# Kernel optimization log

Measured on AMD Instinct MI355X. Metric: run time of the kernel, lower is better.

The kernel has to match this reference:

```python
"""Hybrid decoder trunk with parallel head groups (Hymba-style), DEPTH layers.

Each layer: h = RMSNorm(x); one combined input projection h @ w_in whose columns are
partitioned among three head groups (each with its own SiLU gate path):
  A: differential attention (4 heads, ALiBi), dense causal, swept in 128-query blocks
  B: sliding-window (128) grouped-query attention with per-head sinks (8 q heads / 2 kv heads, ALiBi), banded blocks
  C: stick-breaking attention (4 heads, no positional encoding, strictly causal), swept in 128-query blocks
Group outputs are gated by SiLU(gate), concatenated, and mapped by one output projection; x += result.
A final RMSNorm is applied after the last layer.

Inputs: x (BATCH, SEQ, D_MODEL) plus per-layer stacked parameters. Output: (BATCH, SEQ, D_MODEL).
"""
import math
import jax, jax.numpy as jnp
from jax import lax
import numpy as np

D_MODEL = 1024
BATCH = 2
SEQ = 8192
DEPTH = 2

HEAD_DIM = 64
D_MIX = D_MODEL
BLOCK = 128
NORM_EPS = 1e-5
A_HEADS = 4
A_QK_DIM = HEAD_DIM // 2
A_V_DIM = HEAD_DIM
A_WIDTH = A_HEADS * A_V_DIM
B_HEADS = 8
B_KV_HEADS = 2
B_GROUP = B_HEADS // B_KV_HEADS
B_WIDTH = B_HEADS * HEAD_DIM
WINDOW = 128
C_HEADS = 4
C_WIDTH = C_HEADS * HEAD_DIM
N_ALIBI_HEADS = A_HEADS + B_HEADS

SPLITS = (
    A_HEADS * 2 * A_QK_DIM, A_HEADS * 2 * A_QK_DIM, A_WIDTH, A_WIDTH,
    B_WIDTH, B_KV_HEADS * HEAD_DIM, B_KV_HEADS * HEAD_DIM, B_WIDTH,
    C_WIDTH, C_WIDTH, C_WIDTH, C_WIDTH,
)
D_IN = sum(SPLITS)
SPLIT_POINTS = tuple(int(v) for v in np.cumsum(SPLITS)[:-1])


def alibi_slopes():
    s = 2.0 ** (-8.0 * np.arange(1, N_ALIBI_HEADS + 1) / N_ALIBI_HEADS)
    s = s.astype(np.float32)
    return jnp.asarray(s[B_HEADS:]), jnp.asarray(s[:B_HEADS])


def rmsnorm(x, g):
    xf = x.astype(jnp.float32)
    y = xf * lax.rsqrt(jnp.mean(xf * xf, axis=-1, keepdims=True) + NORM_EPS)
    return (y * g.astype(jnp.float32)).astype(x.dtype)


def diff_attention(q, k, v, lam, slopes):
    b, s = q.shape[:2]
    nblk = s // BLOCK
    scale = A_QK_DIM ** -0.5
    kpos = jnp.arange(s)
    qb = q.reshape(b, nblk, BLOCK, A_HEADS, 2, A_QK_DIM).transpose(1, 0, 2, 3, 4, 5)

    def one_block(args):
        qblk, i = args
        qpos = i * BLOCK + jnp.arange(BLOCK)
        sc = jnp.einsum('bqhmd,bkhmd->bhmqk', qblk, k,
                        preferred_element_type=jnp.float32) * scale
        dist = (qpos[:, None] - kpos[None, :]).astype(jnp.float32)
        sc = sc - (slopes[:, None, None, None] * dist)[None]
        sc = jnp.where((dist >= 0)[None, None, None], sc, -jnp.inf)
        p = jax.nn.softmax(sc, axis=-1)
        w = p[:, :, 0] - lam * p[:, :, 1]
        return jnp.einsum('bhqk,bkhd->bqhd', w.astype(v.dtype), v)

    out = lax.map(one_block, (qb, jnp.arange(nblk)))
    return out.transpose(1, 0, 2, 3, 4).reshape(b, s, A_HEADS, A_V_DIM)


def window_attention(q, k, v, sinks, slopes):
    b, s = q.shape[:2]
    nblk = s // BLOCK
    qb = q.reshape(b, nblk, BLOCK, B_KV_HEADS, B_GROUP, HEAD_DIM)

    def banded(t):
        tb = t.reshape(b, nblk, BLOCK, B_KV_HEADS, HEAD_DIM)
        prev = jnp.pad(tb, ((0, 0), (1, 0), (0, 0), (0, 0), (0, 0)))[:, :-1]
        return jnp.concatenate([prev, tb], axis=2)

    kb, vb = banded(k), banded(v)
    sc = jnp.einsum('bnqhgd,bnkhd->bnhgqk', qb, kb,
                    preferred_element_type=jnp.float32) * HEAD_DIM ** -0.5
    qi = jnp.arange(BLOCK)
    kj = jnp.arange(2 * BLOCK) - BLOCK
    dist = qi[:, None] - kj[None, :]
    blk = jnp.arange(nblk)
    valid = ((dist >= 0) & (dist < WINDOW))[None] & \
        ((blk[:, None, None] * BLOCK + kj[None, None, :]) >= 0)
    sl = slopes.reshape(B_KV_HEADS, B_GROUP)
    sc = sc - sl[:, :, None, None] * dist.astype(jnp.float32)
    sc = jnp.where(valid[None, :, None, None], sc, -jnp.inf)
    sink_col = jnp.broadcast_to(
        sinks.reshape(B_KV_HEADS, B_GROUP)[None, None, :, :, None, None].astype(jnp.float32),
        sc.shape[:-1] + (1,))
    p = jax.nn.softmax(jnp.concatenate([sc, sink_col], axis=-1), axis=-1)[..., :-1]
    out = jnp.einsum('bnhgqk,bnkhd->bnqhgd', p.astype(v.dtype), vb)
    return out.reshape(b, s, B_HEADS, HEAD_DIM)


def stick_breaking_attention(q, k, v):
    b, s = q.shape[:2]
    nblk = s // BLOCK
    scale = HEAD_DIM ** -0.5
    kpos = jnp.arange(s)
    qb = q.reshape(b, nblk, BLOCK, C_HEADS, HEAD_DIM).transpose(1, 0, 2, 3, 4)

    def one_block(args):
        qblk, i = args
        qpos = i * BLOCK + jnp.arange(BLOCK)
        z = jnp.einsum('bqhd,bkhd->bhqk', qblk, k,
                       preferred_element_type=jnp.float32) * scale
        past = kpos[None, :] < qpos[:, None]
        log_beta = jax.nn.log_sigmoid(z)
        log_1m_beta = jnp.where(past, jax.nn.log_sigmoid(-z), 0.0)
        tail = lax.cumsum(log_1m_beta, axis=3, reverse=True) - log_1m_beta
        a = jnp.where(past, jnp.exp(log_beta + tail), 0.0)
        return jnp.einsum('bhqk,bkhd->bqhd', a.astype(v.dtype), v)

    out = lax.map(one_block, (qb, jnp.arange(nblk)))
    return out.transpose(1, 0, 2, 3, 4).reshape(b, s, C_HEADS, HEAD_DIM)


def hybrid_layer(x, norm_g, w_in, lq1, lk1, lq2, lk2, subln_g, sinks, w_out, layer_idx):
    b, s, _ = x.shape
    slopes_a, slopes_b = alibi_slopes()
    h = rmsnorm(x, norm_g)
    proj = jnp.einsum('bsd,de->bse', h, w_in)
    (aq, ak, av, ag, bq, bk, bv, bg, cq, ck, cv, cg) = jnp.split(proj, SPLIT_POINTS, axis=-1)

    lambda_init = 0.8 - 0.6 * math.exp(-0.3 * layer_idx)
    lam = (jnp.exp(jnp.sum(lq1.astype(jnp.float32) * lk1.astype(jnp.float32)))
           - jnp.exp(jnp.sum(lq2.astype(jnp.float32) * lk2.astype(jnp.float32)))
           + lambda_init)
    ya = diff_attention(aq.reshape(b, s, A_HEADS, 2, A_QK_DIM),
                        ak.reshape(b, s, A_HEADS, 2, A_QK_DIM),
                        av.reshape(b, s, A_HEADS, A_V_DIM), lam, slopes_a)
    ya = rmsnorm(ya, subln_g) * (1.0 - lambda_init)
    ya = ya.reshape(b, s, A_WIDTH) * jax.nn.silu(ag)

    yb = window_attention(bq.reshape(b, s, B_HEADS, HEAD_DIM),
                          bk.reshape(b, s, B_KV_HEADS, HEAD_DIM),
                          bv.reshape(b, s, B_KV_HEADS, HEAD_DIM), sinks, slopes_b)
    yb = yb.reshape(b, s, B_WIDTH) * jax.nn.silu(bg)

    yc = stick_breaking_attention(cq.reshape(b, s, C_HEADS, HEAD_DIM),
                                  ck.reshape(b, s, C_HEADS, HEAD_DIM),
                                  cv.reshape(b, s, C_HEADS, HEAD_DIM))
    yc = yc.reshape(b, s, C_WIDTH) * jax.nn.silu(cg)

    y = jnp.concatenate([ya, yb, yc], axis=-1)
    return x + jnp.einsum('bse,ed->bsd', y, w_out)


def setup_inputs(seed: int = 0) -> dict:
    key = jax.random.key(seed)
    ks = jax.random.split(key, 12)
    f32 = jnp.float32
    return {
        "x": jax.random.normal(ks[0], (BATCH, SEQ, D_MODEL), f32),
        "norm_g": 1.0 + 0.02 * jax.random.normal(ks[1], (DEPTH, D_MODEL), f32),
        "w_in": jax.random.normal(ks[2], (DEPTH, D_MODEL, D_IN), f32) * D_MODEL ** -0.5,
        "lambda_q1": 0.1 * jax.random.normal(ks[3], (DEPTH, A_QK_DIM), f32),
        "lambda_k1": 0.1 * jax.random.normal(ks[4], (DEPTH, A_QK_DIM), f32),
        "lambda_q2": 0.1 * jax.random.normal(ks[5], (DEPTH, A_QK_DIM), f32),
        "lambda_k2": 0.1 * jax.random.normal(ks[6], (DEPTH, A_QK_DIM), f32),
        "subln_g": 1.0 + 0.02 * jax.random.normal(ks[7], (DEPTH, A_V_DIM), f32),
        "sinks": 0.5 * jax.random.normal(ks[8], (DEPTH, B_HEADS), f32),
        "w_out": jax.random.normal(ks[9], (DEPTH, D_MIX, D_MODEL), f32) * D_MIX ** -0.5,
        "final_g": 1.0 + 0.02 * jax.random.normal(ks[10], (D_MODEL,), f32),
    }


def reference(x, norm_g, w_in, lambda_q1, lambda_k1, lambda_q2, lambda_k2, subln_g, sinks, w_out, final_g):
    for l in range(DEPTH):
        x = hybrid_layer(x, norm_g[l], w_in[l], lambda_q1[l], lambda_k1[l], lambda_q2[l],
                         lambda_k2[l], subln_g[l], sinks[l], w_out[l], l)
    return rmsnorm(x, final_g)
```

## Files before the change

### kernel.hip

```cpp
#include <hip/hip_runtime.h>
#include <hip/hip_cooperative_groups.h>
#include <cstdio>
namespace cg = cooperative_groups;

#define DI __device__ __forceinline__
#define LAS __attribute__((address_space(3)))
typedef unsigned short u16;
typedef __attribute__((ext_vector_type(8))) __bf16 bf16x8;
typedef __attribute__((ext_vector_type(2))) __bf16 bf16x2;
typedef __attribute__((ext_vector_type(16))) float f32x16;
typedef __attribute__((ext_vector_type(2))) float f32x2;
typedef __attribute__((ext_vector_type(4))) unsigned u32x4;
typedef __attribute__((ext_vector_type(2))) unsigned u32x2;
typedef __attribute__((ext_vector_type(4))) float f32x4;

constexpr int SEQ = 8192, NBATCH = 2, DM = 1024, MTOK = NBATCH * SEQ, DIN = 3328, DEPTH = 2, NVH = 10;
constexpr float EPS = 1e-5f, LOG2E = 1.4426950408889634f;
constexpr int LSTR = 72;
constexpr int SMEM_U16 = 8 * 64 * LSTR;
constexpr int N_ITEMS_XCD = 128 + 64 + 64;
#ifndef REP_PREP
#define REP_PREP 1
#endif
#ifndef REP_G0
#define REP_G0 1
#endif
#ifndef REP_ATT
#define REP_ATT 1
#endif
#ifndef REP_LO
#define REP_LO 0
#endif
#ifndef REP_HI
#define REP_HI N_ITEMS_XCD
#endif

struct Params {
  const float *x, *norm_g, *w_in, *lq1, *lk1, *lq2, *lk2, *subln_g, *sinks, *w_out, *final_g;
  float* out;
  u16* wtin;
  u16* wtout;
  u16* xg;
  u16* proj;
  u16* vt;
  u16* y;
  float* ss;
  unsigned* ctr;
  unsigned* bar;
  float* x2;
  size_t never;
};

DI unsigned pk2(float a, float b) {
  f32x2 v = {a, b};
  bf16x2 r = __builtin_convertvector(v, bf16x2);
  return __builtin_bit_cast(unsigned, r);
}
DI uint2 pk4(float a, float b, float c, float d) { uint2 r; r.x = pk2(a, b); r.y = pk2(c, d); return r; }
DI float bflo(unsigned v) { return __uint_as_float(v << 16); }
DI float bfhi(unsigned v) { return __uint_as_float(v & 0xffff0000u); }
DI float ex2(float x) { return __builtin_amdgcn_exp2f(x); }

DI float lg2(float x) { return __builtin_amdgcn_logf(x); }
DI f32x16 mfma(bf16x8 a, bf16x8 b, f32x16 c) { return __builtin_amdgcn_mfma_f32_32x32x16_bf16(a, b, c, 0, 0, 0); }
DI bf16x8 ldsv(const u16* p) { return *(const bf16x8*)p; }
DI float silu(float g) { return g * __builtin_amdgcn_rcpf(1.f + ex2(-g * LOG2E)); }
DI int tid_now(int wv) {
  int t;
  asm volatile("v_mbcnt_lo_u32_b32 %0, -1, 0\n\tv_mbcnt_hi_u32_b32 %0, -1, %0" : "=v"(t));
  return wv * 64 + t;
}
DI float shx(float v, int lane, int o = 32) {
  return __int_as_float(__builtin_amdgcn_ds_bpermute((lane ^ o) << 2, __float_as_int(v)));
}
template <typename T> DI volatile LAS T* lds_fresh(volatile LAS T* q) { asm volatile("" : "+v"(q)); return q; }
DI float wave_sum(float v, int lane) {
#pragma unroll
  for (int o = 32; o >= 1; o >>= 1) v += shx(v, lane, o);
  return v;
}


#define XB_TMO      128
#define XB_XCNT(j)  (256  + 64 * (j))
#define XB_XSUB(j)  (1280 + 64 * (j))
#define XB_XGEN(j)  (2304 + 64 * (j))
#define XB_TOP      3328
#define XB_TOPGEN   3392
#define XCD_BAR_WORDS 3456
#define XB_SPIN_CAP (1u << 18)
DI unsigned xb_ld(unsigned* p) { return __hip_atomic_load(p, __ATOMIC_RELAXED, __HIP_MEMORY_SCOPE_AGENT); }
DI unsigned xb_add(unsigned* p, unsigned v) { return __hip_atomic_fetch_add(p, v, __ATOMIC_RELAXED, __HIP_MEMORY_SCOPE_AGENT); }
DI unsigned xb_xcc_id() { return (unsigned)__builtin_amdgcn_s_getreg((3 << 11) | 20) & 0xFu; }
#define XB_SPIN(cond, bar) do { unsigned _sp = 0; while (cond) { __builtin_amdgcn_s_sleep(1); \
    if ((++_sp & 255u) == 0u) { if (xb_ld(&(bar)[XB_TMO])) break; if (_sp > XB_SPIN_CAP) { atomicAdd(&(bar)[XB_TMO], 1u); break; } } } } while (0)
struct XcdBarrier { unsigned* bar; unsigned x; volatile LAS unsigned* st; int wv; };
DI XcdBarrier xcd_barrier_post(unsigned* bar, volatile LAS unsigned* st, int wv) {
  XcdBarrier b; b.bar = bar; b.x = xb_xcc_id(); b.st = st; b.wv = wv;
  if (tid_now(wv) == 0) (void)xb_add(&bar[XB_XCNT(b.x)], 1u);
  return b;
}
DI void xcd_barrier_complete(unsigned* bar, unsigned x, unsigned& nloc, unsigned& nx) {
  const unsigned G = gridDim.x * gridDim.y * gridDim.z;
  unsigned sum, cnt, mine, sp = 0u;
  for (;;) {
    sum = 0u; cnt = 0u; mine = 0u;
#pragma unroll
    for (unsigned j = 0; j < 16; ++j) { const unsigned c = xb_ld(&bar[XB_XCNT(j)]); sum += c; cnt += (c > 0u) ? 1u : 0u; mine = (j == x) ? c : mine; }
    if (sum == G) break;
    __builtin_amdgcn_s_sleep(1);
    if ((++sp & 255u) == 0u) { if (xb_ld(&bar[XB_TMO])) break; if (sp > XB_SPIN_CAP) { atomicAdd(&bar[XB_TMO], 1u); break; } }
  }
  nloc = mine > 0u ? mine : 1u; nx = cnt > 0u ? cnt : 1u;
}
DI void xcd_barrier(const XcdBarrier& b) {
  asm volatile("s_waitcnt vmcnt(0)" ::: "memory");
  __syncthreads();
  if (tid_now(b.wv) == 0) {
    unsigned* bar = b.bar;
    __builtin_amdgcn_s_waitcnt(0);
    volatile LAS unsigned* st = lds_fresh(b.st);
    unsigned nloc = st[0], nx = st[1];
    if (nloc == 0u) { xcd_barrier_complete(bar, b.x, nloc, nx); st[0] = nloc; st[1] = nx; }
    const unsigned old = xb_add(&bar[XB_XSUB(b.x)], 1u);
    const unsigned gen = old / nloc;
    if (old + 1u == (gen + 1u) * nloc) {
      __builtin_amdgcn_fence(__ATOMIC_RELEASE, "agent");
      asm volatile("s_waitcnt vmcnt(0)" ::: "memory");
      const unsigned og = xb_add(&bar[XB_TOP], 1u);
      const unsigned tg = og / nx;
      if (og + 1u == (tg + 1u) * nx) xb_add(&bar[XB_TOPGEN], 1u);
      else XB_SPIN(xb_ld(&bar[XB_TOPGEN]) == tg, bar);
      __builtin_amdgcn_fence(__ATOMIC_ACQUIRE, "agent");
      xb_add(&bar[XB_XGEN(b.x)], 1u);
      asm volatile("s_waitcnt vmcnt(0)" ::: "memory");
    } else {
      XB_SPIN(xb_ld(&bar[XB_XGEN(b.x)]) == gen, bar);
      __builtin_amdgcn_fence(__ATOMIC_ACQUIRE, "agent");
      asm volatile("s_waitcnt vmcnt(0)" ::: "memory");
    }
  }
  __syncthreads();
}

DI void phase_prep(const Params& p, u16* sm, int wv) {
  const int tid = tid_now(wv), nb = gridDim.x, bid = blockIdx.x;
  float* smf = (float*)sm;
  constexpr int T_IN = DEPTH * 16 * 52, T_OUT = DEPTH * 16 * 16;
  for (int t = bid; t < T_IN + T_OUT; t += nb) {
    const float* src; u16* dst; int N, kt, nt; const float* gsc = nullptr;
    if (t < T_IN) {
      int l = t / 832, rr = t % 832; kt = rr / 52; nt = rr % 52; N = DIN;
      src = p.w_in + (size_t)l * 1024 * DIN; dst = p.wtin + (size_t)l * DIN * 1024; gsc = p.norm_g + l * DM;
    } else {
      int u = t - T_IN; int l = u / 256, rr = u % 256; kt = rr / 16; nt = rr % 16; N = 1024;
      src = p.w_out + (size_t)l * 1024 * 1024; dst = p.wtout + (size_t)l * 1024 * 1024;
    }
    __syncthreads();
#pragma unroll
    for (int i = 0; i < 4; ++i) {
      const int k = i * 16 + (tid >> 4), n4 = (tid & 15) * 4;
      const f32x4 v = *(const f32x4*)(src + (size_t)(kt * 64 + k) * N + nt * 64 + n4);
      const float gk = gsc ? gsc[kt * 64 + k] : 1.f;
      smf[(n4 + 0) * 65 + k] = v[0] * gk; smf[(n4 + 1) * 65 + k] = v[1] * gk;
      smf[(n4 + 2) * 65 + k] = v[2] * gk; smf[(n4 + 3) * 65 + k] = v[3] * gk;
    }
    __syncthreads();
#pragma unroll
    for (int j = 0; j < 2; ++j) {
      const int c = tid + 256 * j, kc = c & 7, n = c >> 3;
      const float* q = smf + n * 65 + kc * 8;
      u32x4 o = {pk2(q[0], q[1]), pk2(q[2], q[3]), pk2(q[4], q[5]), pk2(q[6], q[7])};
      *(u32x4*)(dst + (size_t)(nt * 64 + n) * 1024 + kt * 64 + kc * 8) = o;
    }
  }
  const int lane = tid & 63;
  {
    for (int row0 = (bid * 4 + (tid >> 6)) * 4; row0 < MTOK; row0 += nb * 16) {
      f32x4 xv[4][4];
#pragma unroll
      for (int q = 0; q < 4; ++q)
#pragma unroll
        for (int j = 0; j < 4; ++j) xv[q][j] = *(const f32x4*)(p.x + (size_t)(row0 + q) * DM + j * 256 + lane * 4);
#pragma unroll
      for (int q = 0; q < 4; ++q) {
        float sq = 0.f;
#pragma unroll
        for (int j = 0; j < 4; ++j) {
          const f32x4 v = xv[q][j];
          sq += v[0] * v[0] + v[1] * v[1] + v[2] * v[2] + v[3] * v[3];
          u32x2 o = {pk2(v[0], v[1]), pk2(v[2], v[3])};
          *(u32x2*)(p.xg + (size_t)(row0 + q) * DM + j * 256 + lane * 4) = o;
        }
        sq = wave_sum(sq, lane);
        if (lane == 0) p.ss[row0 + q] = sq;
      }
    }
  }
  for (int i = bid * 256 + tid; i < 2 * MTOK; i += nb * 256) p.ss[MTOK + i] = 0.f;
  if (bid == 0 && tid < 64) p.ctr[tid] = 0u;
}

constexpr int GSTR = 80;
DI f32x4 mfma16(bf16x8 a, bf16x8 b, f32x4 c) { return __builtin_amdgcn_mfma_f32_16x16x32_bf16(a, b, c, 0, 0, 0); }

template <bool VT>
DI void gemm_kslab(f32x4 (&acc)[8][4], const u16* sA, const u16* sB, int wm, int wn, int fr, int fq) {
#pragma unroll
  for (int ks = 0; ks < 2; ++ks) {
    bf16x8 tb[4], ta[8];
#pragma unroll
    for (int j = 0; j < 4; ++j) tb[j] = ldsv(sB + (wn * 64 + 16 * j + fr) * GSTR + ks * 32 + 8 * fq);
#pragma unroll
    for (int i = 0; i < 8; ++i) ta[i] = ldsv(sA + (wm * 128 + 16 * i + fr) * GSTR + ks * 32 + 8 * fq);
#pragma unroll
    for (int i = 0; i < 8; ++i)
#pragma unroll
      for (int j = 0; j < 4; ++j)
        acc[i][j] = VT ? mfma16(ta[i], tb[j], acc[i][j]) : mfma16(tb[j], ta[i], acc[i][j]);
  }
  __builtin_amdgcn_sched_group_barrier(0x100, 6, 0);
#pragma unroll
  for (int g = 0; g < 6; ++g) {
    __builtin_amdgcn_sched_group_barrier(0x008, 4, 0);
    __builtin_amdgcn_sched_group_barrier(0x100, 1, 0);
  }
  __builtin_amdgcn_sched_group_barrier(0x100, 6, 0);
  __builtin_amdgcn_sched_group_barrier(0x008, 8, 0);
#pragma unroll
  for (int g = 0; g < 6; ++g) {
    __builtin_amdgcn_sched_group_barrier(0x008, 4, 0);
    __builtin_amdgcn_sched_group_barrier(0x100, 1, 0);
  }
  __builtin_amdgcn_sched_group_barrier(0x008, 8, 0);
}

template <bool VT>
DI void gemm_mainloop(f32x4 (&acc)[8][4], const char* abase, const char* bbase, unsigned toff, u16* sA, u16* sB, int loff, int wm, int wn, int fr, int fq) {
  const __amdgpu_buffer_rsrc_t ra_rs = __builtin_amdgcn_make_buffer_rsrc((void*)abase, (short)0, 256 * 2048, 0x00020000);
  const __amdgpu_buffer_rsrc_t rb_rs = __builtin_amdgcn_make_buffer_rsrc((void*)bbase, (short)0, 128 * 2048, 0x00020000);
  u32x4 ra[8], rb[4];
#pragma unroll
  for (int i = 0; i < 8; ++i) ra[i] = __builtin_amdgcn_raw_buffer_load_b128(ra_rs, (int)toff, i * 65536, 0);
#pragma unroll
  for (int i = 0; i < 4; ++i) rb[i] = __builtin_amdgcn_raw_buffer_load_b128(rb_rs, (int)toff, i * 65536, 0);
#pragma unroll 1
  for (int kt = 0; kt < 16; ++kt) {
    __syncthreads();
#pragma unroll
    for (int i = 0; i < 8; ++i) *(u32x4*)(sA + loff + i * 32 * GSTR) = ra[i];
#pragma unroll
    for (int i = 0; i < 4; ++i) *(u32x4*)(sB + loff + i * 32 * GSTR) = rb[i];
    if (kt + 1 < 16) {
      const int ko = (kt + 1) * 128;
#pragma unroll
      for (int i = 0; i < 8; ++i) ra[i] = __builtin_amdgcn_raw_buffer_load_b128(ra_rs, (int)toff, i * 65536 + ko, 0);
#pragma unroll
      for (int i = 0; i < 4; ++i) rb[i] = __builtin_amdgcn_raw_buffer_load_b128(rb_rs, (int)toff, i * 65536 + ko, 0);
    }
    __syncthreads();
    gemm_kslab<VT>(acc, sA, sB, wm, wn, fr, fq);
  }
}

template <int EPI>
DI void gemm_tile(const Params& p, int layer, int mt, int nt, u16* sm, int wv) {
  const int tid = tid_now(wv), w = tid >> 6;
  int lane = tid & 63, fr = lane & 15, fq = lane >> 4;
  const u16* A = (EPI == 0) ? p.xg : p.y;
  const u16* Bt = (EPI == 0) ? p.wtin + (size_t)layer * DIN * 1024 : p.wtout + (size_t)layer * 1024 * 1024;
  const int m0 = mt * 256, n0 = nt * 128;
  const char* abase = (const char*)(A + (size_t)m0 * 1024);
  const char* bbase = (const char*)(Bt + (size_t)n0 * 1024);
  const unsigned toff = (unsigned)(tid >> 3) * 2048u + (unsigned)(tid & 7) * 16u;
  const int loff = (tid >> 3) * GSTR + (tid & 7) * 8;
  u16* sA = sm;
  u16* sB = sm + 256 * GSTR;
  f32x4 acc[8][4];
#pragma unroll
  for (int i = 0; i < 8; ++i)
#pragma unroll
    for (int j = 0; j < 4; ++j)
#pragma unroll
      for (int e = 0; e < 4; ++e) acc[i][j][e] = 0.f;

  bool vtile = false;
  if (EPI == 0) vtile = (nt == 4 || nt == 5 || nt == 13 || nt == 22 || nt == 23);
  int wm = w >> 1, wn = w & 1;

  if (EPI == 0 && vtile) { asm volatile("; v-tile main loop" ::: "memory"); gemm_mainloop<true>(acc, abase, bbase, toff, sA, sB, loff, wm, wn, fr, fq); }
  else { asm volatile("; main loop" ::: "memory"); gemm_mainloop<false>(acc, abase, bbase, toff, sA, sB, loff, wm, wn, fr, fq); }

  {
    const int t2 = tid_now(wv);
    const int l2 = t2 & 63, w2 = t2 >> 6;
    lane = l2; fr = l2 & 15; fq = l2 >> 4; wm = w2 >> 1; wn = w2 & 1;
  }
  if (EPI == 0) {
    const float* ssl = p.ss + (size_t)layer * MTOK;
    __syncthreads();
    u16* stg = sm + (wm * 2 + wn) * (128 * LSTR);
    if (!vtile) {
      const float qsc = (nt < 2) ? 0.17677669529663687f * LOG2E
                        : ((nt >= 8 && nt < 12) || nt == 18 || nt == 19) ? 0.125f * LOG2E : 1.f;
#pragma unroll
      for (int i = 0; i < 8; ++i) {
        const int m = m0 + wm * 128 + 16 * i + fr;
        const float rs = __builtin_amdgcn_rsqf(ssl[m] * (1.f / DM) + EPS) * qsc;
        u16* d = stg + (16 * i + fr) * LSTR + 4 * fq;
#pragma unroll
        for (int j = 0; j < 4; ++j) {
          u32x2 v = {pk2(acc[i][j][0] * rs, acc[i][j][1] * rs), pk2(acc[i][j][2] * rs, acc[i][j][3] * rs)};
          *(u32x2*)(d + 16 * j) = v;
        }
      }
      u16* gdst = p.proj + (size_t)(m0 + wm * 128) * DIN + n0 + wn * 64;
#pragma unroll
      for (int t = 0; t < 16; ++t) {
        const int c = lane + 64 * t, row = c >> 3, kc = c & 7;
        const u32x4 v = *(const u32x4*)(stg + row * LSTR + kc * 8);
        *(u32x4*)(gdst + (size_t)row * DIN + kc * 8) = v;
      }
    } else {
      const int vbase = (nt == 4) ? 0 : (nt == 5) ? 2 : (nt == 13) ? 4 : (nt == 22) ? 6 : 8;
      const int bb = m0 / SEQ, s0 = m0 % SEQ;
      constexpr int VSTR = 136;
#pragma unroll
      for (int i = 0; i < 8; ++i) {
        float rs[4];
#pragma unroll
        for (int e = 0; e < 4; ++e) rs[e] = __builtin_amdgcn_rsqf(ssl[m0 + wm * 128 + 16 * i + 4 * fq + e] * (1.f / DM) + EPS);
        const int pos = 16 * i + 8 * (fq & 1) + 4 * (fq >> 1);
#pragma unroll
        for (int j = 0; j < 4; ++j) {
          u32x2 v = {pk2(acc[i][j][0] * rs[0], acc[i][j][1] * rs[1]), pk2(acc[i][j][2] * rs[2], acc[i][j][3] * rs[3])};
          *(u32x2*)(stg + (16 * j + fr) * VSTR + pos) = v;
        }
      }
      u16* gdst = p.vt + ((size_t)(bb * NVH + vbase + wn) * 64) * SEQ + s0 + wm * 128;
#pragma unroll
      for (int t = 0; t < 16; ++t) {
        const int c = lane + 64 * t, row = c >> 4, kc = c & 15;
        const u32x4 v = *(const u32x4*)(stg + row * VSTR + kc * 8);
        *(u32x4*)(gdst + (size_t)row * SEQ + kc * 8) = v;
      }
    }
  } else {
    const bool has_next = (layer + 1 < DEPTH);
    float* ssn = p.ss + (size_t)(layer + 1) * MTOK;
    __syncthreads();
    float* stg = (float*)(sm + (wm * 2 + wn) * (128 * LSTR));
    const int kc = lane & 15;
#pragma unroll
    for (int hh = 0; hh < 2; ++hh) {
#pragma unroll
      for (int i2 = 0; i2 < 4; ++i2)
#pragma unroll
        for (int j = 0; j < 4; ++j)
          *(f32x4*)(stg + (16 * i2 + fr) * 68 + 16 * j + 4 * fq) = acc[4 * hh + i2][j];
      const size_t mrow0 = (size_t)(m0 + wm * 128 + 64 * hh);
      u16* xrow = p.xg + mrow0 * DM + n0 + wn * 64 + kc * 4;
      u16* x2row = (u16*)p.x2 + mrow0 * DM + n0 + wn * 64 + kc * 4;
      u32x2 xb[16];
#pragma unroll
      for (int t = 0; t < 16; ++t) xb[t] = *(const u32x2*)(xrow + (size_t)((lane >> 4) + 4 * t) * DM);
#pragma unroll
      for (int t = 0; t < 16; ++t) {
        const int row = (lane >> 4) + 4 * t;
        const f32x4 a4 = *(const f32x4*)(stg + row * 68 + kc * 4);
        const float v0 = bflo(xb[t][0]) + a4[0], v1 = bfhi(xb[t][0]) + a4[1], v2 = bflo(xb[t][1]) + a4[2], v3 = bfhi(xb[t][1]) + a4[3];
        float sq = v0 * v0 + v1 * v1 + v2 * v2 + v3 * v3;
        u32x2 pv = {pk2(v0, v1), pk2(v2, v3)};
        if (has_next) *(u32x2*)(xrow + (size_t)row * DM) = pv;
        else *(u32x2*)(x2row + (size_t)row * DM) = pv;
        sq += shx(sq, lane, 1); sq += shx(sq, lane, 2); sq += shx(sq, lane, 4); sq += shx(sq, lane, 8);
        if (kc == 0) atomicAdd(ssn + mrow0 + row, sq);
      }
    }
  }
}

template <int MODE, int KS0, int NKS>
DI void qk_scores(f32x16& s0, f32x16& s1, const u16* Ks, const bf16x8 (&qf)[4], float sl2, int dl, float mref,
                  bool need_mask, int r, int h, int rs, const int (&lo)[4]) {
  asm volatile("" : "+v"(dl));
  const float nb = -sl2 * (float)dl - mref;
#pragma unroll
  for (int i = 0; i < 16; ++i) {
    const int ci = (i & 3) + 8 * (i >> 2);
    s0[i] = fmaf(sl2, (float)ci, nb);
    s1[i] = fmaf(sl2, (float)(ci + 32), nb);
  }
#pragma unroll
  for (int ks = 0; ks < NKS; ++ks) {
    bf16x8 k0 = ldsv(Ks + lo[KS0 + ks]);
    bf16x8 k1 = ldsv(Ks + 32 * rs + lo[KS0 + ks]);
    s0 = mfma(k0, qf[KS0 + ks], s0);
    s1 = mfma(k1, qf[KS0 + ks], s1);
  }
  if (need_mask) {
#pragma unroll
    for (int i = 0; i < 16; ++i) {
      const int ci = (i & 3) + 8 * (i >> 2);
      bool v0 = (MODE == 0) ? (ci <= dl) : (ci <= dl && ci > dl - 128);
      bool v1 = (MODE == 0) ? (ci + 32 <= dl) : (ci + 32 <= dl && ci + 32 > dl - 128);
      s0[i] = v0 ? s0[i] : -INFINITY;
      s1[i] = v1 ? s1[i] : -INFINITY;
    }
  }
}
template <int MODE, int KS0, int NKS>
DI void softmax_pv(const bf16x8 (&qf)[4], const u16* Ks, const u16* Vs, float& m, f32x16& ls, f32x16& o0, f32x16& o1,
                   float sl2, int dl, bool need_mask, bool first, int r, int h, int rs, const int (&lo)[4]) {
  f32x16 s0, s1;
  qk_scores<MODE, KS0, NKS>(s0, s1, Ks, qf, sl2, dl, m, need_mask, r, h, rs, lo);
  if (__any(first || !(ls[0] <= 1.0e12f))) {
    float tmax = -INFINITY;
#pragma unroll
    for (int i = 0; i < 16; ++i) tmax = fmaxf(tmax, fmaxf(s0[i], s1[i]));
    tmax = fmaxf(tmax, shx(tmax, r + 32 * h));
    const float lref = (ls[0] > 1.f) ? lg2(ls[0]) : 0.f;
    const float delta = first ? tmax : fmaxf(fmaxf(tmax, lref), 0.f);
    m += delta;
    const float alpha = ex2(-delta);
#pragma unroll
    for (int e = 0; e < 16; ++e) { o0[e] *= alpha; o1[e] *= alpha; ls[e] *= alpha; }
#pragma unroll
    for (int i = 0; i < 16; ++i) { s0[i] -= delta; s1[i] -= delta; }
  }
#pragma unroll
  for (int i = 0; i < 16; ++i) { s0[i] = ex2(s0[i]); s1[i] = ex2(s1[i]); }
  const u32x4 one4 = {0x3f803f80u, 0x3f803f80u, 0x3f803f80u, 0x3f803f80u};
  const bf16x8 ones = __builtin_bit_cast(bf16x8, one4);
#pragma unroll
  for (int kk = 0; kk < 4; ++kk) {
    const int s = kk & 1;
    unsigned u0, u1, u2, u3;
    if (kk < 2) {
      u0 = pk2(s0[8 * s], s0[8 * s + 1]); u1 = pk2(s0[8 * s + 2], s0[8 * s + 3]);
      u2 = pk2(s0[8 * s + 4], s0[8 * s + 5]); u3 = pk2(s0[8 * s + 6], s0[8 * s + 7]);
    } else {
      u0 = pk2(s1[8 * s], s1[8 * s + 1]); u1 = pk2(s1[8 * s + 2], s1[8 * s + 3]);
      u2 = pk2(s1[8 * s + 4], s1[8 * s + 5]); u3 = pk2(s1[8 * s + 6], s1[8 * s + 7]);
    }
    u32x4 uu = {u0, u1, u2, u3};
    bf16x8 pf = __builtin_bit_cast(bf16x8, uu);
    bf16x8 v0 = ldsv(Vs + lo[kk]);
    bf16x8 v1 = ldsv(Vs + 32 * rs + lo[kk]);
    o0 = mfma(v0, pf, o0);
    o1 = mfma(v1, pf, o1);
    ls = mfma(ones, pf, ls);
  }
}

DI void pv_frag_step(f32x16& s0, f32x16& s1, const u16* Vs, f32x16& o0, f32x16& o1, f32x16& ls, int rs, const int (&lo)[4]) {
  const u32x4 one4 = {0x3f803f80u, 0x3f803f80u, 0x3f803f80u, 0x3f803f80u};
  const bf16x8 ones = __builtin_bit_cast(bf16x8, one4);
#pragma unroll
  for (int i = 0; i < 16; ++i) { s0[i] = ex2(s0[i]); s1[i] = ex2(s1[i]); }
#pragma unroll
  for (int kk = 0; kk < 4; ++kk) {
    const int s = kk & 1;
    unsigned u0, u1, u2, u3;
    if (kk < 2) {
      u0 = pk2(s0[8 * s], s0[8 * s + 1]); u1 = pk2(s0[8 * s + 2], s0[8 * s + 3]);
      u2 = pk2(s0[8 * s + 4], s0[8 * s + 5]); u3 = pk2(s0[8 * s + 6], s0[8 * s + 7]);
    } else {
      u0 = pk2(s1[8 * s], s1[8 * s + 1]); u1 = pk2(s1[8 * s + 2], s1[8 * s + 3]);
      u2 = pk2(s1[8 * s + 4], s1[8 * s + 5]); u3 = pk2(s1[8 * s + 6], s1[8 * s + 7]);
    }
    u32x4 uu = {u0, u1, u2, u3};
    bf16x8 pf = __builtin_bit_cast(bf16x8, uu);
    bf16x8 v0 = ldsv(Vs + lo[kk]);
    bf16x8 v1 = ldsv(Vs + 32 * rs + lo[kk]);
    o0 = mfma(v0, pf, o0);
    o1 = mfma(v1, pf, o1);
    ls = mfma(ones, pf, ls);
  }
}
DI void mask_causal(f32x16& s0, f32x16& s1, int dl) {
#pragma unroll
  for (int i = 0; i < 16; ++i) {
    const int ci = (i & 3) + 8 * (i >> 2);
    s0[i] = (ci <= dl) ? s0[i] : -INFINITY;
    s1[i] = (ci + 32 <= dl) ? s1[i] : -INFINITY;
  }
}
DI void diff_softmax_pv(const bf16x8 (&qf)[4], const u16* Ks, const u16* Vs, float& m, f32x16& ls0, f32x16& ls1,
                        f32x16 (&o)[2][2], float sl2, int dl, bool need_mask, bool first, int r, int h, int rs, const int (&lo)[4]) {
  f32x16 b0, b1;
  const float nb = -sl2 * (float)dl - m;
#pragma unroll
  for (int i = 0; i < 16; ++i) {
    const int ci = (i & 3) + 8 * (i >> 2);
    b0[i] = fmaf(sl2, (float)ci, nb);
    b1[i] = fmaf(sl2, (float)(ci + 32), nb);
  }
  {
    f32x16 s0 = mfma(ldsv(Ks + lo[0]), qf[0], b0);
    f32x16 s1 = mfma(ldsv(Ks + 32 * rs + lo[0]), qf[0], b1);
    s0 = mfma(ldsv(Ks + lo[1]), qf[1], s0);
    s1 = mfma(ldsv(Ks + 32 * rs + lo[1]), qf[1], s1);
    if (need_mask) mask_causal(s0, s1, dl);
    if (__any(first || !(ls0[0] <= 1.0e12f) || !(ls1[0] <= 1.0e12f))) {
      float tmax = -INFINITY;
#pragma unroll
      for (int i = 0; i < 16; ++i) tmax = fmaxf(tmax, fmaxf(s0[i], s1[i]));
      tmax = fmaxf(tmax, shx(tmax, r + 32 * h));
      const float lmx = fmaxf(ls0[0], ls1[0]);
      const float lref = (lmx > 1.f) ? lg2(lmx) : 0.f;
      const float delta = first ? tmax : fmaxf(fmaxf(tmax, lref), 0.f);
      m += delta;
      const float alpha = ex2(-delta);
#pragma unroll
      for (int e = 0; e < 16; ++e) {
        o[0][0][e] *= alpha; o[0][1][e] *= alpha; o[1][0][e] *= alpha; o[1][1][e] *= alpha;
        ls0[e] *= alpha; ls1[e] *= alpha;
        s0[e] -= delta; s1[e] -= delta; b0[e] -= delta; b1[e] -= delta;
      }
    }
    pv_frag_step(s0, s1, Vs, o[0][0], o[0][1], ls0, rs, lo);
  }
  {
    f32x16 s0 = mfma(ldsv(Ks + lo[2]), qf[2], b0);
    f32x16 s1 = mfma(ldsv(Ks + 32 * rs + lo[2]), qf[2], b1);
    s0 = mfma(ldsv(Ks + lo[3]), qf[3], s0);
    s1 = mfma(ldsv(Ks + 32 * rs + lo[3]), qf[3], s1);
    if (need_mask) mask_causal(s0, s1, dl);
    pv_frag_step(s0, s1, Vs, o[1][0], o[1][1], ls1, rs, lo);
  }
}

DI void stick_pv(f32x16& s0, f32x16& s1, float& R, f32x16& o0, f32x16& o1, const u16* Vs, int dl,
                 bool need_mask, int r, int h) {
  float x[32];
#pragma unroll
  for (int t = 0; t < 2; ++t)
#pragma unroll
    for (int i = 0; i < 16; ++i) {
      const int ci = 32 * t + (i & 3) + 8 * (i >> 2);
      float a = t ? s1[i] : s0[i];
      float z = __builtin_amdgcn_fmed3f(a, -126.f, 126.f);
      float e = ex2(-z);
      float lb = -lg2(1.f + e);
      float xi = lb - z;
      if (need_mask) {
        bool valid = (ci < dl);
        xi = valid ? xi : 0.f;
        lb = valid ? lb : -INFINITY;
      }
      x[16 * t + i] = xi;
      if (t) s1[i] = lb; else s0[i] = lb;
    }
  float gs[8], pg[8], pr[8];
#pragma unroll
  for (int g = 0; g < 8; ++g) {
    gs[g] = (x[4 * g] + x[4 * g + 1]) + (x[4 * g + 2] + x[4 * g + 3]);
    pg[g] = shx(gs[g], r + 32 * h);
    pr[g] = gs[g] + pg[g];
  }
  float suf = 0.f;
#pragma unroll
  for (int g = 7; g >= 0; --g) {
    float base = R + suf + (h == 0 ? pg[g] : 0.f);
    float t3 = base, t2 = t3 + x[4 * g + 3], t1 = t2 + x[4 * g + 2], t0 = t1 + x[4 * g + 1];
    const int i = 4 * (g & 3);
    if (g >= 4) {
      s1[i] = ex2(s1[i] + t0); s1[i + 1] = ex2(s1[i + 1] + t1); s1[i + 2] = ex2(s1[i + 2] + t2); s1[i + 3] = ex2(s1[i + 3] + t3);
    } else {
      s0[i] = ex2(s0[i] + t0); s0[i + 1] = ex2(s0[i + 1] + t1); s0[i + 2] = ex2(s0[i + 2] + t2); s0[i + 3] = ex2(s0[i + 3] + t3);
    }
    suf += pr[g];
  }
  R += suf;
#pragma unroll
  for (int kk = 0; kk < 4; ++kk) {
    const int s = kk & 1;
    unsigned u0, u1, u2, u3;
    if (kk < 2) {
      u0 = pk2(s0[8 * s], s0[8 * s + 1]); u1 = pk2(s0[8 * s + 2], s0[8 * s + 3]);
      u2 = pk2(s0[8 * s + 4], s0[8 * s + 5]); u3 = pk2(s0[8 * s + 6], s0[8 * s + 7]);
    } else {
      u0 = pk2(s1[8 * s], s1[8 * s + 1]); u1 = pk2(s1[8 * s + 2], s1[8 * s + 3]);
      u2 = pk2(s1[8 * s + 4], s1[8 * s + 5]); u3 = pk2(s1[8 * s + 6], s1[8 * s + 7]);
    }
    u32x4 uu = {u0, u1, u2, u3};
    bf16x8 pf = __builtin_bit_cast(bf16x8, uu);
    bf16x8 v0 = ldsv(Vs + r * LSTR + kk * 16 + 8 * h);
    bf16x8 v1 = ldsv(Vs + (32 + r) * LSTR + kk * 16 + 8 * h);
    o0 = mfma(v0, pf, o0);
    o1 = mfma(v1, pf, o1);
  }
}

DI void load_gate_rows(u32x2 (&gv)[8], const u16* grow0, int lane) {
#pragma unroll
  for (int t = 0; t < 8; ++t) gv[t] = *(const u32x2*)(grow0 + (size_t)((lane >> 4) + 4 * t) * DIN + (lane & 15) * 4);
}
DI void store_y(const f32x16& oa, const f32x16& ob, float mult, const float* sg, const u32x2 (&gv)[8], u16* yrow0, float* stg,
                int lane, int r, int h) {
#pragma unroll
  for (int dt = 0; dt < 2; ++dt)
#pragma unroll
    for (int g = 0; g < 4; ++g) {
      f32x4 v;
      v[0] = (dt ? ob[4 * g] : oa[4 * g]) * mult; v[1] = (dt ? ob[4 * g + 1] : oa[4 * g + 1]) * mult;
      v[2] = (dt ? ob[4 * g + 2] : oa[4 * g + 2]) * mult; v[3] = (dt ? ob[4 * g + 3] : oa[4 * g + 3]) * mult;
      *(f32x4*)(stg + r * 68 + 32 * dt + 8 * g + 4 * h) = v;
    }
  const int kc = lane & 15;
  f32x4 sv = {1.f, 1.f, 1.f, 1.f};
  if (sg) sv = *(const f32x4*)(sg + kc * 4);
#pragma unroll
  for (int t = 0; t < 8; ++t) {
    const int row = (lane >> 4) + 4 * t;
    const f32x4 v = *(const f32x4*)(stg + row * 68 + kc * 4);
    float y0 = v[0] * sv[0] * silu(bflo(gv[t][0]));
    float y1 = v[1] * sv[1] * silu(bfhi(gv[t][0]));
    float y2 = v[2] * sv[2] * silu(bflo(gv[t][1]));
    float y3 = v[3] * sv[3] * silu(bfhi(gv[t][1]));
    u32x2 yo = {pk2(y0, y1), pk2(y2, y3)};
    *(u32x2*)(yrow0 + (size_t)row * DM + kc * 4) = yo;
  }
}

DI void attn_item_A(const Params& p, int layer, int b, int head, int qb, u16* sm, float lam, float lam_init, int wv) {
  const int tid = tid_now(wv), lane = tid & 63, w = tid >> 6, r = lane & 31, h = lane >> 5;
  const int qsub = w & 1, kh = w >> 1;
  const int q0 = qb * 64, q0w = q0 + 32 * qsub, qpos = q0w + r;
  const int qoff = head * 64, koff = 256 + head * 64, vh = head, goff = 768 + head * 64, yoff = head * 64;
  const u16* projb = p.proj + (size_t)b * SEQ * DIN;
  u16* Kb0 = sm + kh * (4 * 64 * 64);

  bf16x8 qf[4];
#pragma unroll
  for (int ks = 0; ks < 4; ++ks) qf[ks] = *(const bf16x8*)(projb + (size_t)qpos * DIN + qoff + 16 * ks + 8 * h);
  const float sl2 = exp2f(-8.f * (float)(9 + head) / 12.f) * LOG2E;
  int lo[4];
#pragma unroll
  for (int c = 0; c < 4; ++c) lo[c] = r * 64 + (((2 * c + h) ^ ((r >> 1) & 7)) * 8);

  const int t7 = tid & 127, wp = t7 >> 6;
  const int csrc = (lane & 7) ^ ((4 * wp + (lane >> 4)) & 7);
  const int row0 = wp * 8 + (lane >> 3);
  const u16* kg = projb + koff + csrc * 8;
  const u16* vg = p.vt + ((size_t)(b * NVH + vh) * 64) * SEQ + csrc * 8;

  float zf = 0.f;
  asm volatile("" : "+v"(zf));
  f32x16 o[2][2];
#pragma unroll
  for (int a = 0; a < 2; ++a)
#pragma unroll
    for (int d = 0; d < 2; ++d)
#pragma unroll
      for (int e = 0; e < 16; ++e) o[a][d][e] = zf;
  float m0 = 0.f, m1 = 0.f;
  f32x16 ls0, ls1;
#pragma unroll
  for (int e = 0; e < 16; ++e) { ls0[e] = zf; ls1[e] = zf; }
  bool started = false;

  const int npairs = (qb >> 1) + 1;
  const int T0 = 2 * (npairs - 1) + kh;
  const bool v0 = (T0 <= qb);
  auto dma_tile = [&](int T, int c) {
    const int k0 = 64 * T;
    u16* Kd = Kb0 + c * (2 * 64 * 64) + wp * (8 * 64);
#pragma unroll
    for (int i = 0; i < 4; ++i) {
      __builtin_amdgcn_global_load_lds((const unsigned*)(kg + (size_t)(k0 + row0 + 16 * i) * DIN), (unsigned*)(Kd + i * 16 * 64), 16, 0, 0);
      __builtin_amdgcn_global_load_lds((const unsigned*)(vg + (size_t)(row0 + 16 * i) * SEQ + k0), (unsigned*)(Kd + 64 * 64 + i * 16 * 64), 16, 0, 0);
    }
  };
  if (v0) dma_tile(T0, 0);
  asm volatile("" :: "v"(qf[0]), "v"(qf[1]), "v"(qf[2]), "v"(qf[3]));
  asm volatile("s_waitcnt vmcnt(0)" ::: "memory");
  __syncthreads();
  for (int j = 0; j < npairs; ++j) {
    if (j + 1 < npairs) dma_tile(T0 - 2 * (j + 1), (j + 1) & 1);
    if (j > 0 || v0) {
      const int T = T0 - 2 * j;
      const u16* Ks = Kb0 + (j & 1) * (2 * 64 * 64);
      const u16* Vs = Ks + 64 * 64;
      const int k0 = 64 * T;
      const bool need_mask = (T == qb);
      const int dl = qpos - k0 - 4 * h;
      diff_softmax_pv(qf, Ks, Vs, m0, ls0, ls1, o, sl2, dl, need_mask, !started, r, h, 64, lo);
      m1 = m0;
      started = true;
    }
    asm volatile("s_waitcnt vmcnt(0)" ::: "memory");
    __syncthreads();
  }

  if (!started) { m0 = -INFINITY; m1 = -INFINITY; }
  float l0 = ls0[0], l1 = ls1[0];
  u32x2 gate[8];
  if (kh == 0) load_gate_rows(gate, projb + (size_t)q0w * DIN + goff, lane);
  float* cb = (float*)sm + (size_t)qsub * 68 * 64 + lane;
  if (kh == 1) {
#pragma unroll
    for (int a = 0; a < 2; ++a)
#pragma unroll
      for (int d = 0; d < 2; ++d)
#pragma unroll
        for (int e = 0; e < 16; ++e) cb[((a * 2 + d) * 16 + e) * 64] = o[a][d][e];
    cb[64 * 64] = m0; cb[65 * 64] = l0; cb[66 * 64] = m1; cb[67 * 64] = l1;
  }
  __syncthreads();
  if (kh == 0) {
    {
      const float mb = cb[64 * 64], lb = cb[65 * 64];
      const float mn = fmaxf(m0, mb), fa = ex2(m0 - mn), fb = ex2(mb - mn);
      l0 = l0 * fa + lb * fb;
#pragma unroll
      for (int d = 0; d < 2; ++d)
#pragma unroll
        for (int e = 0; e < 16; ++e) o[0][d][e] = o[0][d][e] * fa + cb[((0 * 2 + d) * 16 + e) * 64] * fb;
    }
    {
      const float mb = cb[66 * 64], lb = cb[67 * 64];
      const float mn = fmaxf(m1, mb), fa = ex2(m1 - mn), fb = ex2(mb - mn);
      l1 = l1 * fa + lb * fb;
#pragma unroll
      for (int d = 0; d < 2; ++d)
#pragma unroll
        for (int e = 0; e < 16; ++e) o[1][d][e] = o[1][d][e] * fa + cb[((1 * 2 + d) * 16 + e) * 64] * fb;
    }
    const float inv0 = 1.f / l0, inv1 = lam / l1;
    float sq = 0.f;
#pragma unroll
    for (int dt = 0; dt < 2; ++dt)
#pragma unroll
      for (int e = 0; e < 16; ++e) {
        float v = o[0][dt][e] * inv0 - o[1][dt][e] * inv1;
        o[0][dt][e] = v;
        sq += v * v;
      }
    sq += shx(sq, lane);
    const float mult = __builtin_amdgcn_rsqf(sq * (1.f / 64.f) + EPS) * (1.f - lam_init);
    store_y(o[0][0], o[0][1], mult, p.subln_g + layer * 64, gate,
            p.y + ((size_t)b * SEQ + q0w) * DM + yoff, (float*)sm + 9216 + w * 2176, lane, r, h);
  }
}

template <int MODE>
DI void attn_item(const Params& p, int layer, int b, int head, int qblk, u16* sm, volatile LAS int* s_done_, int wv) {
  const int tid = tid_now(wv), lane = tid & 63, w = tid >> 6, r = lane & 31, h = lane >> 5;
  const int q0 = qblk * 128, q0w = q0 + 32 * w, qpos = q0w + r;
  int qoff, koff, vh, goff, yoff;
  if (MODE == 1) { qoff = 1024 + head * 64; koff = 1536 + (head >> 2) * 64; vh = 4 + (head >> 2); goff = 1792 + head * 64; yoff = 256 + head * 64; }
  else { qoff = 2304 + head * 64; koff = 2560 + head * 64; vh = 6 + head; goff = 3072 + head * 64; yoff = 768 + head * 64; }
  const u16* projb = p.proj + (size_t)b * SEQ * DIN;
  u16* Ks = sm;
  u16* Vs = sm + 64 * LSTR;

  bf16x8 qf[4];
#pragma unroll
  for (int ks = 0; ks < 4; ++ks) qf[ks] = *(const bf16x8*)(projb + (size_t)qpos * DIN + qoff + 16 * ks + 8 * h);

  float sl2 = 0.f;
  if (MODE == 1) sl2 = exp2f(-8.f * (float)(1 + head) / 12.f) * LOG2E;
  int lo[4];
#pragma unroll
  for (int c = 0; c < 4; ++c) lo[c] = r * LSTR + c * 16 + 8 * h;

  int it0 = 0, ntiles;
  if (MODE == 1) { ntiles = 4; it0 = (qblk == 0) ? 2 : 0; }
  else ntiles = 2 * (qblk + 1);

  const u16* kg = projb + koff + (tid & 7) * 8;
  const u16* vg = p.vt + ((size_t)(b * NVH + vh) * 64) * SEQ + (tid & 7) * 8;
  const int row0 = tid >> 3;
  const int loff = row0 * LSTR + (tid & 7) * 8;

  f32x16 o[2];
#pragma unroll
  for (int d = 0; d < 2; ++d)
#pragma unroll
    for (int e = 0; e < 16; ++e) o[d][e] = 0.f;
  float m0 = -INFINITY, R = 0.f;
  f32x16 ls0;
#pragma unroll
  for (int e = 0; e < 16; ++e) ls0[e] = (MODE == 1) ? 1.f : 0.f;
  if (MODE == 1) m0 = p.sinks[layer * 8 + head] * LOG2E;
  int wdone = 0;
  volatile LAS int* s_done = lds_fresh(s_done_);
  if (MODE == 2 && lane == 0) s_done[w] = 0;

  auto tile_k0 = [&](int it) -> int {
    if (MODE == 1) return q0 - 128 + 64 * it;
    return 64 * (ntiles - 1 - it);
  };
  u32x2 gate[8];
  load_gate_rows(gate, projb + (size_t)q0w * DIN + goff, lane);
  bool stop = false;
  for (int base = 0; base < ntiles && !stop; base += 4) {
    u32x4 rk[4][2], rv[4][2];
#pragma unroll
    for (int c = 0; c < 4; ++c) {
      const int it = base + c;
      if (it >= it0 && it < ntiles) {
        const int k0 = tile_k0(it);
#pragma unroll
        for (int i = 0; i < 2; ++i) {
          rk[c][i] = *(const u32x4*)(kg + (size_t)(k0 + row0 + 32 * i) * DIN);
          rv[c][i] = *(const u32x4*)(vg + (size_t)(row0 + 32 * i) * SEQ + k0);
        }
      }
    }
    __syncthreads();
    if (MODE == 2 && base > 0 && (s_done[0] & s_done[1] & s_done[2] & s_done[3])) { stop = true; }
    if (!stop) {
#pragma unroll
      for (int c = 0; c < 4; ++c) {
        const int it = base + c;
        if (it >= it0 && it < ntiles) {
#pragma unroll
          for (int i = 0; i < 2; ++i) {
            *(u32x4*)(Ks + c * (2 * 64 * LSTR) + loff + i * 32 * LSTR) = rk[c][i];
            *(u32x4*)(Vs + c * (2 * 64 * LSTR) + loff + i * 32 * LSTR) = rv[c][i];
          }
        }
      }
    }
    __syncthreads();
    if (!stop) {
#pragma unroll
      for (int c = 0; c < 4; ++c) {
        const int it = base + c;
        if (it >= it0 && it < ntiles) {
          const u16* Kc = Ks + c * (2 * 64 * LSTR);
          const u16* Vc = Vs + c * (2 * 64 * LSTR);
          const int k0 = tile_k0(it);
          bool skip, need_mask;
          if (MODE == 1) { skip = (k0 > q0w + 31) || (k0 + 63 < q0w - 127); need_mask = true; }
          else { skip = (k0 >= q0w + 31) || wdone; need_mask = (k0 + 63 >= q0w); }
          if (!skip) {
            const int dl = qpos - k0 - 4 * h;
            if (MODE == 1) {
              softmax_pv<1, 0, 4>(qf, Kc, Vc, m0, ls0, o[0], o[1], sl2, dl, need_mask, false, r, h, LSTR, lo);
            } else {
              f32x16 sa[2];
#pragma unroll
              for (int e = 0; e < 16; ++e) { sa[0][e] = 0.f; sa[1][e] = 0.f; }
#pragma unroll
              for (int t = 0; t < 2; ++t)
#pragma unroll
                for (int ks = 0; ks < 4; ++ks) {
                  bf16x8 kf = ldsv(Kc + (32 * t + r) * LSTR + ks * 16 + 8 * h);
                  sa[t] = mfma(kf, qf[ks], sa[t]);
                }
              stick_pv(sa[0], sa[1], R, o[0], o[1], Vc, dl, need_mask, r, h);
              wdone = __all(R < -160.f) ? 1 : 0;
            }
          }
        }
      }
      if (MODE == 2 && lane == 0) s_done[w] = wdone;
    }
  }
  __syncthreads();

  float inv = 1.f;
  if (MODE == 1) inv = 1.f / ls0[0];
  store_y(o[0], o[1], inv, nullptr, gate, p.y + ((size_t)b * SEQ + q0w) * DM + yoff,
          (float*)sm + 9216 + w * 2176, lane, r, h);
}

DI void attn_item_B2(const Params& p, int layer, int b, int head0, int qblk, u16* sm, int wv) {
  asm volatile("" : "+s"(head0));
  const int tid = tid_now(wv), lane = tid & 63, w = tid >> 6, r = lane & 31, h = lane >> 5;
  const int q0 = qblk * 128, q0w = q0 + 32 * w, qpos = q0w + r;
  const int koff = 1536 + (head0 >> 2) * 64, vh = 4 + (head0 >> 2);
  const u16* projb = p.proj + (size_t)b * SEQ * DIN;
  u16* Ks = sm;
  u16* Vs = sm + 64 * LSTR;
  const int it0 = (qblk == 0) ? 2 : 0;

  bf16x8 qf[2][4];
  u32x2 gate[2][8];
#pragma unroll
  for (int hh = 0; hh < 2; ++hh) {
#pragma unroll
    for (int ks = 0; ks < 4; ++ks)
      qf[hh][ks] = *(const bf16x8*)(projb + (size_t)qpos * DIN + 1024 + (head0 + hh) * 64 + 16 * ks + 8 * h);
    load_gate_rows(gate[hh], projb + (size_t)q0w * DIN + 1792 + (head0 + hh) * 64, lane);
  }
  int lo[4];
#pragma unroll
  for (int c = 0; c < 4; ++c) lo[c] = r * LSTR + c * 16 + 8 * h;

  const u16* kg = projb + koff + (tid & 7) * 8;
  const u16* vg = p.vt + ((size_t)(b * NVH + vh) * 64) * SEQ + (tid & 7) * 8;
  const int row0 = tid >> 3;
  const int loff = row0 * LSTR + (tid & 7) * 8;
  {
    u32x4 rk[4][2], rv[4][2];
#pragma unroll
    for (int c = 0; c < 4; ++c) {
      if (c >= it0) {
        const int k0 = q0 - 128 + 64 * c;
#pragma unroll
        for (int i = 0; i < 2; ++i) {
          rk[c][i] = *(const u32x4*)(kg + (size_t)(k0 + row0 + 32 * i) * DIN);
          rv[c][i] = *(const u32x4*)(vg + (size_t)(row0 + 32 * i) * SEQ + k0);
        }
      }
    }
    __syncthreads();
#pragma unroll
    for (int c = 0; c < 4; ++c) {
      if (c >= it0) {
#pragma unroll
        for (int i = 0; i < 2; ++i) {
          *(u32x4*)(Ks + c * (2 * 64 * LSTR) + loff + i * 32 * LSTR) = rk[c][i];
          *(u32x4*)(Vs + c * (2 * 64 * LSTR) + loff + i * 32 * LSTR) = rv[c][i];
        }
      }
    }
    __syncthreads();
  }
  float zf = 0.f, onef = 1.f;
  asm volatile("" : "+v"(zf), "+v"(onef));
  f32x16 o[2][2], ls[2];
  float mref[2];
#pragma unroll
  for (int hh = 0; hh < 2; ++hh) {
    const int head = head0 + hh;
    const float sl2 = exp2f(-8.f * (float)(1 + head) / 12.f) * LOG2E;
#pragma unroll
    for (int e = 0; e < 16; ++e) { o[hh][0][e] = zf; o[hh][1][e] = zf; ls[hh][e] = onef; }
    mref[hh] = p.sinks[layer * 8 + head] * LOG2E;
#pragma unroll
    for (int c = 0; c < 4; ++c) {
      if (c >= it0) {
        const int k0 = q0 - 128 + 64 * c;
        const bool skip = (k0 > q0w + 31) || (k0 + 63 < q0w - 127);
        if (!skip) {
          const int dl = qpos - k0 - 4 * h;
          softmax_pv<1, 0, 4>(qf[hh], Ks + c * (2 * 64 * LSTR), Vs + c * (2 * 64 * LSTR), mref[hh], ls[hh], o[hh][0], o[hh][1],
                              sl2, dl, true, false, r, h, LSTR, lo);
        }
      }
    }
  }
  __syncthreads();
#pragma unroll
  for (int hh = 0; hh < 2; ++hh)
    store_y(o[hh][0], o[hh][1], 1.f / ls[hh][0], nullptr, gate[hh], p.y + ((size_t)b * SEQ + q0w) * DM + 256 + (head0 + hh) * 64,
            (float*)sm + 9216 + w * 2176, lane, r, h);
}

__global__ void __launch_bounds__(256, 2) hymba_mega(Params p) {
  cg::grid_group grid = cg::this_grid();
  __shared__ __attribute__((aligned(16))) u16 sm[SMEM_U16];
  __shared__ int s_item;
  __shared__ int s_done[4];
  const int wv = __builtin_amdgcn_readfirstlane((int)threadIdx.x >> 6);
  const int bid = blockIdx.x, nb = gridDim.x;
  const int xcd = bid & 7, lb = bid >> 3, nxb = nb >> 3;
  __shared__ __attribute__((aligned(16))) unsigned xb_words[4];
  if (tid_now(wv) == 0) { xb_words[0] = 0u; xb_words[1] = 0u; xb_words[2] = 0u; xb_words[3] = 0u; }
  __syncthreads();
  const XcdBarrier gb = xcd_barrier_post(p.bar, (volatile LAS unsigned*)xb_words, wv);
  if (p.never) grid.sync();

  for (int rep = 0; rep < REP_PREP; ++rep) { phase_prep(p, sm, wv); xcd_barrier(gb); }

  for (int layer = 0; layer < DEPTH; ++layer) {
    for (int rep = 0; rep < REP_G0; ++rep) {
      for (int u = lb; u < 8 * 26; u += nxb) gemm_tile<0>(p, layer, xcd + 8 * (u & 7), u >> 3, sm, wv);
      xcd_barrier(gb);
    }

    {
      const float lam_init = 0.8f - 0.6f * expf(-0.3f * (float)layer);
      float d1 = 0.f, d2 = 0.f;
      for (int i = 0; i < 32; ++i) {
        d1 += p.lq1[layer * 32 + i] * p.lk1[layer * 32 + i];
        d2 += p.lq2[layer * 32 + i] * p.lk2[layer * 32 + i];
      }
      const float lam = expf(d1) - expf(d2) + lam_init;
      for (int rep = 0; rep < REP_ATT; ++rep) {
      if (rep) xcd_barrier(gb);
      unsigned* qctr = p.ctr + (rep * 2 + layer) * 8 + xcd;
      for (;;) {
        __syncthreads();
        volatile LAS int* sit = lds_fresh((volatile LAS int*)&s_item);
        if (tid_now(wv) == 0) *sit = (int)atomicAdd(qctr, 1u);
        __syncthreads();
        const int item = *sit;
        if (item >= N_ITEMS_XCD) break;
        const int slot = (item < 128) ? 0 : (item < 192) ? 1 : 3, per = (item < 128) ? 0 : (item < 192) ? item - 128 : item - 192;
        if (slot == 0 || slot == 2) {
          const int ia = item;
          if (!(rep && (0 < REP_LO || 128 > REP_HI)))
          attn_item_A(p, layer, xcd >> 2, xcd & 3, 127 - ia, sm, lam, lam_init, wv);
        } else if (slot == 1) {
// ... 86 lines not shown
```

Baseline: 867.6 us.

## Compute diff-attention row sums with 16x16 MFMA and move GEMM barrier before prefetch

In the differential-attention kernel, the 32x32 MFMA row-sum accumulator (16 floats per lane, per half) becomes a 16x16x16 MFMA with a 4-float accumulator. A masked ones fragment selects the rows, and a bpermute fetches each lane's own row sum. This frees VGPRs and cuts MFMA cycles spent on the ones-multiply, in exchange for extra cross-lane shuffles in the rescale path and at the end. Separately, in the GEMM main loop the second barrier now sits before the next-slab global prefetch instead of after it, so the loads are issued after the LDS stores are synchronized.

```diff
diff --git a/kernel.hip b/kernel.hip
--- a/kernel.hip
+++ b/kernel.hip
@@ -251,6 +251,7 @@
     for (int i = 0; i < 8; ++i) *(u32x4*)(sA + loff + i * 32 * GSTR) = ra[i];
 #pragma unroll
     for (int i = 0; i < 4; ++i) *(u32x4*)(sB + loff + i * 32 * GSTR) = rb[i];
+    __syncthreads();
     if (kt + 1 < 16) {
       const int ko = (kt + 1) * 128;
 #pragma unroll
@@ -258,7 +259,6 @@
 #pragma unroll
       for (int i = 0; i < 4; ++i) rb[i] = __builtin_amdgcn_raw_buffer_load_b128(rb_rs, (int)toff, i * 65536 + ko, 0);
     }
-    __syncthreads();
     gemm_kslab<VT>(acc, sA, sB, wm, wn, fr, fq);
   }
 }
@@ -453,9 +453,7 @@
   }
 }
 
-DI void pv_frag_step(f32x16& s0, f32x16& s1, const u16* Vs, f32x16& o0, f32x16& o1, f32x16& ls, int rs, const int (&lo)[4]) {
-  const u32x4 one4 = {0x3f803f80u, 0x3f803f80u, 0x3f803f80u, 0x3f803f80u};
-  const bf16x8 ones = __builtin_bit_cast(bf16x8, one4);
+DI void pv_frag_step(f32x16& s0, f32x16& s1, const u16* Vs, f32x16& o0, f32x16& o1, f32x4& ls, bf16x8 ones, int rs, const int (&lo)[4]) {
 #pragma unroll
   for (int i = 0; i < 16; ++i) { s0[i] = ex2(s0[i]); s1[i] = ex2(s1[i]); }
 #pragma unroll
@@ -475,7 +473,7 @@
     bf16x8 v1 = ldsv(Vs + 32 * rs + lo[kk]);
     o0 = mfma(v0, pf, o0);
     o1 = mfma(v1, pf, o1);
-    ls = mfma(ones, pf, ls);
+    ls = mfma16(ones, pf, ls);
   }
 }
 DI void mask_causal(f32x16& s0, f32x16& s1, int dl) {
@@ -486,7 +484,18 @@
     s1[i] = (ci + 32 <= dl) ? s1[i] : -INFINITY;
   }
 }
-DI void diff_softmax_pv(const bf16x8 (&qf)[4], const u16* Ks, const u16* Vs, float& m, f32x16& ls0, f32x16& ls1,
+DI float bperm(float v, int srclane) { return __int_as_float(__builtin_amdgcn_ds_bpermute(srclane << 2, __float_as_int(v))); }
+DI float own_rowsum(const f32x4& ls, int r) {
+  const float a = bperm(ls[0], r & 15), b = bperm(ls[1], r & 15);
+  return (r >> 4) ? b : a;
+}
+DI bf16x8 rowsum_ones(int lane) {
+  const int fr16 = lane & 15, g = lane >> 4;
+  const unsigned w = (fr16 < 2 && fr16 == (g & 1)) ? 0x3f803f80u : 0u;
+  const u32x4 v = {w, w, w, w};
+  return __builtin_bit_cast(bf16x8, v);
+}
+DI void diff_softmax_pv(const bf16x8 (&qf)[4], const u16* Ks, const u16* Vs, float& m, f32x4& ls0, f32x4& ls1, bf16x8 ones,
                         f32x16 (&o)[2][2], float sl2, int dl, bool need_mask, bool first, int r, int h, int rs, const int (&lo)[4]) {
   f32x16 b0, b1;
   const float nb = -sl2 * (float)dl - m;
@@ -502,24 +511,25 @@
     s0 = mfma(ldsv(Ks + lo[1]), qf[1], s0);
     s1 = mfma(ldsv(Ks + 32 * rs + lo[1]), qf[1], s1);
     if (need_mask) mask_causal(s0, s1, dl);
-    if (__any(first || !(ls0[0] <= 1.0e12f) || !(ls1[0] <= 1.0e12f))) {
+    if (__any(first || !(ls0[0] <= 1.0e12f) || !(ls0[1] <= 1.0e12f) || !(ls1[0] <= 1.0e12f) || !(ls1[1] <= 1.0e12f))) {
       float tmax = -INFINITY;
 #pragma unroll
       for (int i = 0; i < 16; ++i) tmax = fmaxf(tmax, fmaxf(s0[i], s1[i]));
       tmax = fmaxf(tmax, shx(tmax, r + 32 * h));
-      const float lmx = fmaxf(ls0[0], ls1[0]);
+      const float lmx = fmaxf(own_rowsum(ls0, r), own_rowsum(ls1, r));
       const float lref = (lmx > 1.f) ? lg2(lmx) : 0.f;
       const float delta = first ? tmax : fmaxf(fmaxf(tmax, lref), 0.f);
       m += delta;
       const float alpha = ex2(-delta);
+      const float alpha_hi = shx(alpha, r + 32 * h, 16);
+      ls0[0] *= alpha; ls0[1] *= alpha_hi; ls1[0] *= alpha; ls1[1] *= alpha_hi;
 #pragma unroll
       for (int e = 0; e < 16; ++e) {
         o[0][0][e] *= alpha; o[0][1][e] *= alpha; o[1][0][e] *= alpha; o[1][1][e] *= alpha;
-        ls0[e] *= alpha; ls1[e] *= alpha;
         s0[e] -= delta; s1[e] -= delta; b0[e] -= delta; b1[e] -= delta;
       }
     }
-    pv_frag_step(s0, s1, Vs, o[0][0], o[0][1], ls0, rs, lo);
+    pv_frag_step(s0, s1, Vs, o[0][0], o[0][1], ls0, ones, rs, lo);
   }
   {
     f32x16 s0 = mfma(ldsv(Ks + lo[2]), qf[2], b0);
@@ -527,7 +537,7 @@
     s0 = mfma(ldsv(Ks + lo[3]), qf[3], s0);
     s1 = mfma(ldsv(Ks + 32 * rs + lo[3]), qf[3], s1);
     if (need_mask) mask_causal(s0, s1, dl);
-    pv_frag_step(s0, s1, Vs, o[1][0], o[1][1], ls1, rs, lo);
+    pv_frag_step(s0, s1, Vs, o[1][0], o[1][1], ls1, ones, rs, lo);
   }
 }
 
@@ -656,9 +666,8 @@
 #pragma unroll
       for (int e = 0; e < 16; ++e) o[a][d][e] = zf;
   float m0 = 0.f, m1 = 0.f;
-  f32x16 ls0, ls1;
-#pragma unroll
-  for (int e = 0; e < 16; ++e) { ls0[e] = zf; ls1[e] = zf; }
+  f32x4 ls0 = {zf, zf, zf, zf}, ls1 = {zf, zf, zf, zf};
+  const bf16x8 ones = rowsum_ones(lane);
   bool started = false;
 
   const int npairs = (qb >> 1) + 1;
@@ -686,7 +695,7 @@
       const int k0 = 64 * T;
       const bool need_mask = (T == qb);
       const int dl = qpos - k0 - 4 * h;
-      diff_softmax_pv(qf, Ks, Vs, m0, ls0, ls1, o, sl2, dl, need_mask, !started, r, h, 64, lo);
+      diff_softmax_pv(qf, Ks, Vs, m0, ls0, ls1, ones, o, sl2, dl, need_mask, !started, r, h, 64, lo);
       m1 = m0;
       started = true;
     }
@@ -695,7 +704,7 @@
   }
 
   if (!started) { m0 = -INFINITY; m1 = -INFINITY; }
-  float l0 = ls0[0], l1 = ls1[0];
+  float l0 = own_rowsum(ls0, r), l1 = own_rowsum(ls1, r);
   u32x2 gate[8];
   if (kh == 0) load_gate_rows(gate, projb + (size_t)q0w * DIN + goff, lane);
   float* cb = (float*)sm + (size_t)qsub * 68 * 64 + lane;
```

Measured after the change: 839.6 us. -3.2%, faster.
